# Optimization experiments

Hardware: AMD Instinct MI355X
Metric: run time of the kernel (lower is better)

## Reference

```python
import math
import jax
import jax.numpy as jnp
from jax import lax


D_MODEL = 1024
BATCH = 4
SEQ = 8192
DEPTH = 2

N_META = 16
BLOCK = 128
N_FRONT = BLOCK - N_META
ROPE_THETA = 500000.0
ROT_FRAC_DIV = 4
EPS = 1e-6
NEG_INF = -1e30
D_FF = 2816

DIFF_HEADS = 4
DIFF_HEAD_DIM = 64
DIFF_V_DIM = 2 * DIFF_HEAD_DIM
DIFF_EPS = 1e-5
MLA_HEADS = 4
MLA_NOPE = 128
MLA_ROPE = 64
MLA_V = 128
MLA_Q_RANK = 256
MLA_KV_RANK = 256
SWA_HEADS = 16
SWA_KV_HEADS = 2
SWA_GROUP = SWA_HEADS // SWA_KV_HEADS
SWA_HEAD_DIM = 64
WINDOW = 128

N_EVEN = (DEPTH + 1) // 2
N_ODD = DEPTH // 2

DIFF_QK_COLS = DIFF_HEADS * 2 * DIFF_HEAD_DIM
DIFF_V_COLS = DIFF_HEADS * DIFF_V_DIM
AB_SPLITS = (DIFF_QK_COLS,
             2 * DIFF_QK_COLS,
             2 * DIFF_QK_COLS + DIFF_V_COLS,
             2 * DIFF_QK_COLS + DIFF_V_COLS + MLA_Q_RANK,
             2 * DIFF_QK_COLS + DIFF_V_COLS + MLA_Q_RANK + MLA_KV_RANK)
AB_IN_COLS = AB_SPLITS[-1] + MLA_ROPE
AB_OUT_COLS = DIFF_V_COLS + MLA_HEADS * MLA_V
SWA_Q_COLS = SWA_HEADS * SWA_HEAD_DIM
SWA_KV_COLS = SWA_KV_HEADS * SWA_HEAD_DIM
SWA_IN_COLS = SWA_Q_COLS + 2 * SWA_KV_COLS


def rms_norm(x, g, eps=EPS):
    xf = x.astype(jnp.float32)
    y = xf * lax.rsqrt(jnp.mean(xf * xf, axis=-1, keepdims=True) + eps)
    return (y * g.astype(jnp.float32)).astype(x.dtype)


def rope_tables(pos, rot_dim):
    inv = ROPE_THETA ** (-jnp.arange(0, rot_dim, 2, dtype=jnp.float32) / rot_dim)
    ang = pos.astype(jnp.float32)[:, None] * inv[None, :]
    return jnp.cos(ang), jnp.sin(ang)


def apply_rope(x, cos, sin):
    half = x.shape[-1] // 2
    x1 = x[..., :half].astype(jnp.float32)
    x2 = x[..., half:].astype(jnp.float32)
    return jnp.concatenate([x1 * cos - x2 * sin, x2 * cos + x1 * sin], axis=-1).astype(x.dtype)


def partial_rope(x, cos, sin):
    r = x.shape[-1] // ROT_FRAC_DIV
    return jnp.concatenate([apply_rope(x[..., :r], cos, sin), x[..., r:]], axis=-1)


def swiglu(x, w_gate, w_up, w_down):
    return (jax.nn.silu(x @ w_gate) * (x @ w_up)) @ w_down


def to_blocks(a):
    b, l = a.shape[:2]
    return jnp.moveaxis(a.reshape((b, l // BLOCK, BLOCK) + a.shape[2:]), 1, 0)


def from_blocks(a):
    a = jnp.moveaxis(a, 0, 1)
    return a.reshape((a.shape[0], a.shape[1] * a.shape[2]) + a.shape[3:])


def causal_mask(q_idx, k_idx, k_valid):
    return (k_idx[None, :] <= q_idx[:, None]) & k_valid[None, :]


def diff_attention(q, k, v, lam, k_valid):
    L = q.shape[1]
    idx = jnp.arange(L)
    scale = DIFF_HEAD_DIM ** -0.5

    def block(args):
        qb, qi = args
        s = jnp.einsum('bqhcd,bkhcd->bhcqk', qb, k).astype(jnp.float32) * scale
        m = causal_mask(qi, idx, k_valid)
        p = jax.nn.softmax(jnp.where(m, s, NEG_INF), axis=-1)
        w = p[:, :, 0] - lam * p[:, :, 1]
        return jnp.einsum('bhqk,bkhe->bqhe', w.astype(v.dtype), v)

    return from_blocks(lax.map(block, (to_blocks(q), idx.reshape(-1, BLOCK))))


def mla_attention(qn, qr, kn, kr, v, k_valid):
    L = qn.shape[1]
    idx = jnp.arange(L)
    scale = (MLA_NOPE + MLA_ROPE) ** -0.5

    def block(args):
        qnb, qrb, qi = args
        s = (jnp.einsum('bqhd,bkhd->bhqk', qnb, kn)
             + jnp.einsum('bqhr,bkr->bhqk', qrb, kr)).astype(jnp.float32) * scale
        m = causal_mask(qi, idx, k_valid)
        p = jax.nn.softmax(jnp.where(m, s, NEG_INF), axis=-1)
        return jnp.einsum('bhqk,bkhe->bqhe', p.astype(v.dtype), v)

    return from_blocks(lax.map(block, (to_blocks(qn), to_blocks(qr), idx.reshape(-1, BLOCK))))


def swa_sink_attention(q, k, v, sinks, k_valid):
    L = q.shape[1]
    scale = SWA_HEAD_DIM ** -0.5
    kp = jnp.pad(k, ((0, 0), (BLOCK, 0), (0, 0), (0, 0)))
    vp = jnp.pad(v, ((0, 0), (BLOCK, 0), (0, 0), (0, 0)))
    validp = jnp.pad(k_valid, (BLOCK, 0))
    meta_k = k[:, N_FRONT:BLOCK]
    meta_v = v[:, N_FRONT:BLOCK]
    sink = sinks.reshape(SWA_KV_HEADS, SWA_GROUP)[None, :, :, None, None].astype(jnp.float32)
    band_off = jnp.arange(2 * BLOCK)
    q_off = jnp.arange(BLOCK)

    def block(args):
        qb, n = args
        start = n * BLOCK
        kb = lax.dynamic_slice_in_dim(kp, start, 2 * BLOCK, axis=1)
        vb = lax.dynamic_slice_in_dim(vp, start, 2 * BLOCK, axis=1)
        kvalid = lax.dynamic_slice_in_dim(validp, start, 2 * BLOCK, axis=0)
        q_idx = start + q_off
        k_idx = start - BLOCK + band_off
        keys = jnp.concatenate([meta_k, kb], axis=1)
        vals = jnp.concatenate([meta_v, vb], axis=1)
        s = jnp.einsum('bqhgd,bkhd->bhgqk', qb, keys).astype(jnp.float32) * scale
        dist = q_idx[:, None] - k_idx[None, :]
        is_meta = (k_idx >= N_FRONT) & (k_idx < BLOCK)
        band = kvalid[None, :] & (dist >= 0) & ((dist < WINDOW) | is_meta[None, :])
        extra = jnp.broadcast_to(n >= 2, (BLOCK, N_META))
        mask = jnp.concatenate([extra, band], axis=-1)
        s = jnp.where(mask, s, NEG_INF)
        m = jnp.maximum(jnp.max(s, axis=-1, keepdims=True), sink)
        e = jnp.exp(s - m)
        p = e / (jnp.sum(e, axis=-1, keepdims=True) + jnp.exp(sink - m))
        return jnp.einsum('bhgqk,bkhe->bqhge', p.astype(vals.dtype), vals)

    return from_blocks(lax.map(block, (to_blocks(q), jnp.arange(L // BLOCK))))


def ab_mixer(h, w_in, lq1, lk1, lq2, lk2, subln, q_norm, w_uq, kv_norm, w_ukv, w_out,
             lambda_init, cos_p, sin_p, cos_m, sin_m, k_valid):
    B, L, _ = h.shape
    proj = h @ w_in
    q_a, k_a, v_a, c_q, c_kv, k_r = jnp.split(proj, list(AB_SPLITS), axis=-1)
    q_a = partial_rope(q_a.reshape(B, L, DIFF_HEADS, 2, DIFF_HEAD_DIM), cos_p[:, None, None, :], sin_p[:, None, None, :])
    k_a = partial_rope(k_a.reshape(B, L, DIFF_HEADS, 2, DIFF_HEAD_DIM), cos_p[:, None, None, :], sin_p[:, None, None, :])
    v_a = v_a.reshape(B, L, DIFF_HEADS, DIFF_V_DIM)
    lam = (jnp.exp(jnp.sum(lq1.astype(jnp.float32) * lk1.astype(jnp.float32)))
           - jnp.exp(jnp.sum(lq2.astype(jnp.float32) * lk2.astype(jnp.float32))) + lambda_init)
    o_a = diff_attention(q_a, k_a, v_a, lam, k_valid)
    o_a = (rms_norm(o_a, subln, DIFF_EPS) * (1.0 - lambda_init)).reshape(B, L, DIFF_V_COLS)
    q_b = (rms_norm(c_q, q_norm) @ w_uq).reshape(B, L, MLA_HEADS, MLA_NOPE + MLA_ROPE)
    qn = q_b[..., :MLA_NOPE]
    qr = apply_rope(q_b[..., MLA_NOPE:], cos_m[:, None, :], sin_m[:, None, :])
    kv = (rms_norm(c_kv, kv_norm) @ w_ukv).reshape(B, L, MLA_HEADS, MLA_NOPE + MLA_V)
    kn = kv[..., :MLA_NOPE]
    v_b = kv[..., MLA_NOPE:]
    kr = apply_rope(k_r, cos_m, sin_m)
    o_b = mla_attention(qn, qr, kn, kr, v_b, k_valid).reshape(B, L, MLA_HEADS * MLA_V)
    return jnp.concatenate([o_a, o_b], axis=-1) @ w_out


def swa_mixer(h, w_qkv, b_qkv, sinks, w_out, b_out, cos_p, sin_p, k_valid):
    B, L, _ = h.shape
    proj = h @ w_qkv + b_qkv
    q, k, v = jnp.split(proj, [SWA_Q_COLS, SWA_Q_COLS + SWA_KV_COLS], axis=-1)
    q = partial_rope(q.reshape(B, L, SWA_HEADS, SWA_HEAD_DIM), cos_p[:, None, :], sin_p[:, None, :])
    k = partial_rope(k.reshape(B, L, SWA_KV_HEADS, SWA_HEAD_DIM), cos_p[:, None, :], sin_p[:, None, :])
    v = v.reshape(B, L, SWA_KV_HEADS, SWA_HEAD_DIM)
    q = q.reshape(B, L, SWA_KV_HEADS, SWA_GROUP, SWA_HEAD_DIM)
    o = swa_sink_attention(q, k, v, sinks, k_valid).reshape(B, L, SWA_Q_COLS)
    return o @ w_out + b_out


def setup_inputs(seed: int = 0) -> dict:
    key = jax.random.key(seed)
    ks = iter(jax.random.split(key, 40))

    def nrm(shape, scale):
        return jax.random.normal(next(ks), shape, jnp.float32) * scale

    def gain(shape):
        return 1.0 + nrm(shape, 0.02)

    D, F = D_MODEL, D_FF
    return {
        "x": nrm((BATCH, SEQ, D), 1.0),
        "meta_tokens": nrm((N_META, D), 1.0),
        "ffn1_norm": gain((DEPTH, D)),
        "ffn1_w_gate": nrm((DEPTH, D, F), D ** -0.5),
        "ffn1_w_up": nrm((DEPTH, D, F), D ** -0.5),
        "ffn1_w_down": nrm((DEPTH, F, D), F ** -0.5),
        "mix_norm": gain((DEPTH, D)),
        "ab_w_in": nrm((N_EVEN, D, AB_IN_COLS), D ** -0.5),
        "diff_lambda_q1": nrm((N_EVEN, DIFF_HEAD_DIM), 0.1),
        "diff_lambda_k1": nrm((N_EVEN, DIFF_HEAD_DIM), 0.1),
        "diff_lambda_q2": nrm((N_EVEN, DIFF_HEAD_DIM), 0.1),
        "diff_lambda_k2": nrm((N_EVEN, DIFF_HEAD_DIM), 0.1),
        "diff_subln": gain((N_EVEN, DIFF_V_DIM)),
        "mla_q_norm": gain((N_EVEN, MLA_Q_RANK)),
        "mla_w_uq": nrm((N_EVEN, MLA_Q_RANK, MLA_HEADS * (MLA_NOPE + MLA_ROPE)), MLA_Q_RANK ** -0.5),
        "mla_kv_norm": gain((N_EVEN, MLA_KV_RANK)),
        "mla_w_ukv": nrm((N_EVEN, MLA_KV_RANK, MLA_HEADS * (MLA_NOPE + MLA_V)), MLA_KV_RANK ** -0.5),
        "ab_w_out": nrm((N_EVEN, AB_OUT_COLS, D), AB_OUT_COLS ** -0.5),
        "swa_w_qkv": nrm((N_ODD, D, SWA_IN_COLS), D ** -0.5),
        "swa_b_qkv": nrm((N_ODD, SWA_IN_COLS), 0.02),
        "swa_sinks": nrm((N_ODD, SWA_HEADS), 0.5),
        "swa_w_out": nrm((N_ODD, SWA_Q_COLS, D), SWA_Q_COLS ** -0.5),
        "swa_b_out": nrm((N_ODD, D), 0.02),
        "ffn2_norm": gain((DEPTH, D)),
        "ffn2_w_gate": nrm((DEPTH, D, F), D ** -0.5),
        "ffn2_w_up": nrm((DEPTH, D, F), D ** -0.5),
        "ffn2_w_down": nrm((DEPTH, F, D), F ** -0.5),
        "final_norm": gain((D,)),
    }


def reference(x, meta_tokens, ffn1_norm, ffn1_w_gate, ffn1_w_up, ffn1_w_down, mix_norm,
              ab_w_in, diff_lambda_q1, diff_lambda_k1, diff_lambda_q2, diff_lambda_k2, diff_subln,
              mla_q_norm, mla_w_uq, mla_kv_norm, mla_w_ukv, ab_w_out,
              swa_w_qkv, swa_b_qkv, swa_sinks, swa_w_out, swa_b_out,
              ffn2_norm, ffn2_w_gate, ffn2_w_up, ffn2_w_down, final_norm):
    B = x.shape[0]
    meta = jnp.broadcast_to(meta_tokens[None].astype(x.dtype), (B, N_META, D_MODEL))
    h = jnp.concatenate([jnp.zeros((B, N_FRONT, D_MODEL), x.dtype), meta, x], axis=1)
    L = h.shape[1]
    idx = jnp.arange(L)
    k_valid = idx >= N_FRONT
    pos = jnp.maximum(idx - N_FRONT, 0)
    cos_p, sin_p = rope_tables(pos, DIFF_HEAD_DIM // ROT_FRAC_DIV)
    cos_m, sin_m = rope_tables(pos, MLA_ROPE)
    for l in range(DEPTH):
        h = h + 0.5 * swiglu(rms_norm(h, ffn1_norm[l]), ffn1_w_gate[l], ffn1_w_up[l], ffn1_w_down[l])
        hn = rms_norm(h, mix_norm[l])
        if l % 2 == 0:
            e = l // 2
            lambda_init = 0.8 - 0.6 * math.exp(-0.3 * l)
# ... rest of the reference not shown
```

## Files before the change

kernel.hip:

```cpp
#include <hip/hip_runtime.h>
#include <hip/hip_cooperative_groups.h>
#include <cstdio>
#include <cstdint>
#include <cmath>
namespace cg = cooperative_groups;
#ifndef MK_PER_PHASE
#define MK_PER_PHASE 0
#endif
#ifndef PROBE_MASK
#define PROBE_MASK 0u
#endif
#ifndef PROBE_N
#define PROBE_N 2
#endif
namespace pg8 {
#define PG8_LAS __attribute__((address_space(3)))
typedef unsigned short bf16_t;
typedef short bf16x8 __attribute__((ext_vector_type(8)));
typedef float f32x4 __attribute__((ext_vector_type(4)));
typedef unsigned u32x4 __attribute__((ext_vector_type(4)));
constexpr int BM = 256, BK = 64, HALF = 128, HTB = HALF * BK * 2  , STAGE_BYTES = 8 * HTB, NXCD = 8, WGM = 8;

__host__ __device__ __forceinline__ int lds_byte(int r, int c) { const int st = (r >> 4) * 2 + (c >> 5), rr = r & 15, cc = c & 31, ob = rr * 64 + cc * 2; return st * 1024 + (ob ^ (((ob >> 9) & 1) << 5)); }
__host__ __device__ __forceinline__ void stage_rc(int b, int& R, int& C) { const int st = b / 1024, sb = b % 1024, swz = sb ^ (((sb >> 9) & 1) << 5); R = (st >> 1) * 16 + swz / 64; C = (st & 1) * 32 + (swz % 64) / 2; }
// ... 251 lines not shown
#pragma unroll
            for (int m = 0; m < 4; ++m) {
                const int row = EPI_ROW(ai, m); if (m == 0) asm volatile("" ::: "memory");
                float ss = 0.f;
#pragma unroll
                for (int bj = 0; bj < 2; ++bj) {
                    const int c = u.pn * 256 + bj * 128 + wc * 32 + fq * 8;
                    float* hp = h + (size_t)row * D + c;
                    f32x4 h0 = __builtin_nontemporal_load((const f32x4*)hp), h1 = __builtin_nontemporal_load((const f32x4*)(hp + 4));
                    h0 += acc[ai][bj][m][0] * alpha; h1 += acc[ai][bj][m][1] * alpha;
                    if (bias) { h0 += *(const GAS f32x4*)(bias + c); h1 += *(const GAS f32x4*)(bias + c + 4); }
                    __builtin_nontemporal_store(h0, (f32x4*)hp); __builtin_nontemporal_store(h1, (f32x4*)(hp + 4));
                    *(u32x4*)(hb + (size_t)row * D + c) = pack8(h0, h1);
                    ss += (h0[0] * h0[0] + h0[1] * h0[1]) + (h0[2] * h0[2] + h0[3] * h0[3]) + (h1[0] * h1[0] + h1[1] * h1[1]) + (h1[2] * h1[2] + h1[3] * h1[3]);
                }
                ss += __shfl_xor(ss, 16); ss += __shfl_xor(ss, 32);
                if (fq == 0) atomicAdd(ssq_out + row, ss);
            }
    }
};

struct EpiWin {
    static constexpr bool PERM = true, AFTER_DRAIN = false;
    unsigned char* ws; float qscale;
    DI void operator()(AccRef acc, const pg8::Unit& u, int wr, int wc, int fr, int fq) const {
        const float* ssq = (const float*)(ws + WS_SSQ) + (size_t)1 * R; float* ssq_cq = (float*)(ws + WS_SSQ) + (size_t)7 * R; float* ssq_ckv = (float*)(ws + WS_SSQ) + (size_t)8 * R;
        bf16_t *QA = (bf16_t*)(ws + WS_QA), *KA = (bf16_t*)(ws + WS_KA), *VA = (bf16_t*)(ws + WS_VA), *CQ = (bf16_t*)(ws + WS_CQ), *CKV = (bf16_t*)(ws + WS_CKV), *KM = (bf16_t*)(ws + WS_KM);
        const float2* tabP = (const float2*)(ws + WS_TABP); const float2* tabM = (const float2*)(ws + WS_TABM);
        const int pn = u.pn;
#pragma unroll
        for (int ai = 0; ai < 2; ++ai)
#pragma unroll
            for (int m = 0; m < 4; ++m) {
                const int row = EPI_ROW(ai, m); asm volatile("" ::: "memory");
                const int pos = row_pos(row);
                const float rstd = rsqrtf(ssq[row] * (1.0f / D) + EPS);
                float ss = 0.f;
#pragma unroll
                for (int bj = 0; bj < 2; ++bj) {
                    const int cl = bj * 128 + wc * 32 + fq * 8;
                    f32x4 v0 = acc[ai][bj][m][0] * rstd, v1 = acc[ai][bj][m][1] * rstd;
                    if (pn < 4) {
                        if ((cl & 63) < 16) rope8(v0, v1, tabP + pos * 8 + ((cl & 63) >> 1));
                        if (pn < 2) { v0 *= qscale; v1 *= qscale; }
                        bf16_t* dst = (pn < 2 ? QA : KA) + (size_t)row * 512 + (pn & 1) * 256 + cl;
                        *(u32x4*)dst = pack8(v0, v1);
                    } else if (pn < 6) {
                        *(u32x4*)(VA + (size_t)row * 512 + (pn - 4) * 256 + cl) = pack8(v0, v1);
                    } else if (pn < 8) {
                        *(u32x4*)((pn == 6 ? CQ : CKV) + (size_t)row * 256 + cl) = pack8(v0, v1);
                        ss += (v0[0] * v0[0] + v0[1] * v0[1]) + (v0[2] * v0[2] + v0[3] * v0[3]) + (v1[0] * v1[0] + v1[1] * v1[1]) + (v1[2] * v1[2] + v1[3] * v1[3]);
                    } else if (cl < 64) {
                        rope8(v0, v1, tabM + pos * 32 + (cl >> 1));
                        const u32x4 w = pack8(v0, v1);
#pragma unroll
                        for (int hh = 0; hh < 4; ++hh) *(u32x4*)(KM + (size_t)row * 768 + hh * 192 + 128 + cl) = w;
                    }
                }
                if (pn == 6 || pn == 7) {
                    ss += __shfl_xor(ss, 16); ss += __shfl_xor(ss, 32);
                    if (fq == 0) atomicAdd((pn == 6 ? ssq_cq : ssq_ckv) + row, ss);
                }
            }
    }
};

struct EpiUq {
    static constexpr bool PERM = true, AFTER_DRAIN = false;
    unsigned char* ws; float qscale;
    DI void operator()(AccRef acc, const pg8::Unit& u, int wr, int wc, int fr, int fq) const {
        const float* ssq_cq = (const float*)(ws + WS_SSQ) + (size_t)7 * R; bf16_t* QM = (bf16_t*)(ws + WS_QM); const float2* tabM = (const float2*)(ws + WS_TABM);
#pragma unroll
        for (int ai = 0; ai < 2; ++ai)
#pragma unroll
            for (int m = 0; m < 4; ++m) {
                const int row = EPI_ROW(ai, m); asm volatile("" ::: "memory");
                const int pos = row_pos(row);
                const float rstd = rsqrtf(ssq_cq[row] * (1.0f / 256) + EPS);
#pragma unroll
                for (int bj = 0; bj < 2; ++bj) {
                    const int c = u.pn * 256 + bj * 128 + wc * 32 + fq * 8;
                    const int d = c % 192;
                    f32x4 v0 = acc[ai][bj][m][0] * rstd, v1 = acc[ai][bj][m][1] * rstd;
                    if (d >= 128) rope8(v0, v1, tabM + pos * 32 + ((d - 128) >> 1));
                    v0 *= qscale; v1 *= qscale;
                    *(u32x4*)(QM + (size_t)row * 768 + c) = pack8(v0, v1);
                }
            }
    }
};

struct EpiUkv {
    static constexpr bool PERM = true, AFTER_DRAIN = false;
    unsigned char* ws; unsigned char* outb;
    DI void operator()(AccRef acc, const pg8::Unit& u, int wr, int wc, int fr, int fq) const {
        const float* ssq_ckv = (const float*)(ws + WS_SSQ) + (size_t)8 * R; bf16_t* KM = (bf16_t*)(ws + WS_KM); bf16_t* VM = (bf16_t*)(outb + OUT_VM);
#pragma unroll
        for (int ai = 0; ai < 2; ++ai)
#pragma unroll
            for (int m = 0; m < 4; ++m) {
                const int row = EPI_ROW(ai, m); asm volatile("" ::: "memory");
                const float rstd = rsqrtf(ssq_ckv[row] * (1.0f / 256) + EPS);
                const int cl = wc * 32 + fq * 8;
                *(u32x4*)(KM + (size_t)row * 768 + u.pn * 192 + cl) = pack8(acc[ai][0][m][0] * rstd, acc[ai][0][m][1] * rstd);
                *(u32x4*)(VM + (size_t)row * 512 + u.pn * 128 + cl) = pack8(acc[ai][1][m][0] * rstd, acc[ai][1][m][1] * rstd);
            }
    }
};

struct EpiQkvS {
    static constexpr bool PERM = true, AFTER_DRAIN = false;
    unsigned char* ws; float qscale;
    DI void operator()(AccRef acc, const pg8::Unit& u, int wr, int wc, int fr, int fq) const {
        const float* ssq = (const float*)(ws + WS_SSQ) + (size_t)4 * R; const float* bias = (const float*)(ws + WS_BQKV); bf16_t *QS = (bf16_t*)(ws + WS_QS), *KS = (bf16_t*)(ws + WS_KS), *VS = (bf16_t*)(ws + WS_VS); const float2* tabP = (const float2*)(ws + WS_TABP);
        const int pn = u.pn;
#pragma unroll
        for (int ai = 0; ai < 2; ++ai)
#pragma unroll
            for (int m = 0; m < 4; ++m) {
                const int row = EPI_ROW(ai, m); asm volatile("" ::: "memory");
                const int pos = row_pos(row);
                const float rstd = rsqrtf(ssq[row] * (1.0f / D) + EPS);
#pragma unroll
                for (int bj = 0; bj < 2; ++bj) {
                    const int cl = bj * 128 + wc * 32 + fq * 8, c = pn * 256 + cl;
                    f32x4 v0 = acc[ai][bj][m][0] * rstd + *(const f32x4*)(bias + c), v1 = acc[ai][bj][m][1] * rstd + *(const f32x4*)(bias + c + 4);
                    const bool isv = (pn == 4 && bj == 1);
                    if (!isv && (cl & 63) < 16) rope8(v0, v1, tabP + pos * 8 + ((cl & 63) >> 1));
                    if (pn < 4) { v0 *= qscale; v1 *= qscale; *(u32x4*)(QS + (size_t)row * 1024 + c) = pack8(v0, v1); }
                    else if (bj == 0) *(u32x4*)(KS + (size_t)row * 128 + cl) = pack8(v0, v1);
                    else *(u32x4*)(VS + (size_t)row * 128 + (cl - 128)) = pack8(v0, v1);
                }
            }
    }
};
#define MFMA32(a, b, c) __builtin_amdgcn_mfma_f32_32x32x16_bf16((a), (b), (c), 0, 0, 0)
typedef short v4i16_t __attribute__((ext_vector_type(4)));
DI s16x4 tr_read(const LAS unsigned char* p) { return __builtin_bit_cast(s16x4, __builtin_amdgcn_ds_read_tr16_b64_v4i16((LAS v4i16_t*)p)); }
DI float xhalf_max(float v) { auto rr = __builtin_amdgcn_permlane32_swap(__float_as_uint(v), __float_as_uint(v), false, false); return fmaxf(__uint_as_float(rr[0]), __uint_as_float(rr[1])); }
DI float xhalf_sum(float v) { auto rr = __builtin_amdgcn_permlane32_swap(__float_as_uint(v), __float_as_uint(v), false, false); return __uint_as_float(rr[0]) + __uint_as_float(rr[1]); }
DI float max3f(float a, float b, float c) { float r; asm("v_max3_f32 %0, %1, %2, %3" : "=v"(r) : "v"(a), "v"(b), "v"(c)); return r; }
DI int crow(int i, int h) { return (i & 3) + 8 * (i >> 2) + 4 * h; }

template <int DQK, int DV, int KP, int VP, bool MASKED, class MaskF>
DI void attn_tile(const LAS unsigned char* Ks, const LAS unsigned char* Vs, const bf16x8 (&qf)[DQK / 16], f32x16 (&o)[DV / 32], float& m, float& l, int lane, const MaskF& allowed) {
    const int r = lane & 31, h = lane >> 5;
    f32x16 s0, s1;
#pragma unroll
    for (int i = 0; i < 16; ++i) { s0[i] = 0.f; s1[i] = 0.f; }
    const LAS unsigned char* kb = Ks + r * KP + h * 16;
    __builtin_amdgcn_s_setprio(1);
#pragma unroll
    for (int ks = 0; ks < DQK / 16; ++ks) {
        if (ks == 6) asm volatile("" ::: "memory");
        const bf16x8 a0 = *(const LAS bf16x8*)(kb + ks * 32);
        const bf16x8 a1 = *(const LAS bf16x8*)(kb + 32 * KP + ks * 32);
        s0 = MFMA32(a0, qf[ks], s0); s1 = MFMA32(a1, qf[ks], s1);
    }
    __builtin_amdgcn_s_setprio(0);
    constexpr bool PFV = (DQK <= 64);
    const int q4 = (lane & 15) >> 2, p4 = lane & 3, blk = (lane >> 4) & 1;
    const LAS unsigned char* vb = Vs + (4 * h + q4) * VP + (16 * blk + 4 * p4) * 2;
    bf16x8 vcur[DV / 32];
    if (PFV) {
#pragma unroll
        for (int dt = 0; dt < DV / 32; ++dt) { const s16x4 lo = tr_read(vb + dt * 64), hi = tr_read(vb + 8 * VP + dt * 64); vcur[dt] = __builtin_shufflevector(lo, hi, 0, 1, 2, 3, 4, 5, 6, 7); }
    }
    asm volatile("" ::: "memory");
    if (MASKED) {
#pragma unroll
        for (int i = 0; i < 16; ++i) { const int k0 = crow(i, h); if (!allowed(k0)) s0[i] = NEGBIG; if (!allowed(32 + k0)) s1[i] = NEGBIG; }
    }
    float mxa = max3f(s0[0], s0[1], s1[0]), mxb = max3f(s0[2], s0[3], s1[1]);
    mxa = max3f(mxa, s1[2], s1[3]);
#pragma unroll
    for (int i = 4; i < 16; i += 4) { mxa = max3f(mxa, s0[i], s0[i + 1]); mxb = max3f(mxb, s0[i + 2], s0[i + 3]); mxa = max3f(mxa, s1[i], s1[i + 1]); mxb = max3f(mxb, s1[i + 2], s1[i + 3]); }
    const float mx = xhalf_max(fmaxf(mxa, mxb));
    const float mn = (mx > m + 8.0f) ? mx : m;
    if (__builtin_amdgcn_ballot_w64(mn != m) != 0ull) {
        const float alpha = __builtin_amdgcn_exp2f(m - mn);
        l *= alpha;
#pragma unroll
        for (int dt = 0; dt < DV / 32; ++dt) o[dt] *= alpha;
        m = mn;
    }
    float ps0 = 0.f, ps1 = 0.f;
#pragma unroll
    for (int i = 0; i < 16; ++i) { s0[i] = __builtin_amdgcn_exp2f(s0[i] - mn); s1[i] = __builtin_amdgcn_exp2f(s1[i] - mn); ps0 += s0[i]; ps1 += s1[i]; }
    l += ps0 + ps1;
    bf16x8 pb[4];
#pragma unroll
    for (int s = 0; s < 2; ++s) {
        u32x4 w0, w1;
        w0.x = pk_bf16(s0[8 * s + 0], s0[8 * s + 1]); w0.y = pk_bf16(s0[8 * s + 2], s0[8 * s + 3]); w0.z = pk_bf16(s0[8 * s + 4], s0[8 * s + 5]); w0.w = pk_bf16(s0[8 * s + 6], s0[8 * s + 7]);
        w1.x = pk_bf16(s1[8 * s + 0], s1[8 * s + 1]); w1.y = pk_bf16(s1[8 * s + 2], s1[8 * s + 3]); w1.z = pk_bf16(s1[8 * s + 4], s1[8 * s + 5]); w1.w = pk_bf16(s1[8 * s + 6], s1[8 * s + 7]);
        pb[s] = __builtin_bit_cast(bf16x8, w0); pb[2 + s] = __builtin_bit_cast(bf16x8, w1);
    }
    __builtin_amdgcn_s_setprio(1);
#pragma unroll
    for (int g = 0; g < 4; ++g) {
        bf16x8 vnext[DV / 32];
        if (PFV) {
            if (g < 3) {
#pragma unroll
                for (int dt = 0; dt < DV / 32; ++dt) { const s16x4 lo = tr_read(vb + (16 * (g + 1)) * VP + dt * 64), hi = tr_read(vb + (16 * (g + 1) + 8) * VP + dt * 64); vnext[dt] = __builtin_shufflevector(lo, hi, 0, 1, 2, 3, 4, 5, 6, 7); }
            }
            asm volatile("" ::: "memory");
        } else {
            asm volatile("" ::: "memory");
#pragma unroll
            for (int dt = 0; dt < DV / 32; ++dt) { const s16x4 lo = tr_read(vb + (16 * g) * VP + dt * 64), hi = tr_read(vb + (16 * g + 8) * VP + dt * 64); vcur[dt] = __builtin_shufflevector(lo, hi, 0, 1, 2, 3, 4, 5, 6, 7); }
        }
#pragma unroll
        for (int dt = 0; dt < DV / 32; ++dt) o[dt] = MFMA32(vcur[dt], pb[g], o[dt]);
        if (PFV && g < 3) {
#pragma unroll
            for (int dt = 0; dt < DV / 32; ++dt) vcur[dt] = vnext[dt];
        }
    }
    __builtin_amdgcn_s_setprio(0);
}

template <int NCH, int N>
DI void tile_load(u32x4 (&reg)[N], const bf16_t* src  , int pitch, int tid) {
#pragma unroll
    for (int i = 0; i < N; ++i) { const int c = tid + 512 * i, key = c / NCH, part = c % NCH; const unsigned off = (unsigned)(key * pitch + part * 8) * 2u;
        reg[i] = *(const u32x4*)((const unsigned char*)src + off); }
}
template <int NCH, int N, int PB>
DI void tile_store(const u32x4 (&reg)[N], LAS unsigned char* buf, int tid) {
#pragma unroll
    for (int i = 0; i < N; ++i) { const int c = tid + 512 * i, key = c / NCH, part = c % NCH; *(LAS u32x4*)(buf + key * PB + part * 16) = reg[i]; }
}

template <int DQK, int DV>
DI void causal_attn(LAS unsigned char* lds, const bf16_t* Qp, int qpitch, const bf16_t* Kp, int kpitch, const bf16_t* Vp, int vpitch, int q0, f32x16 (&o)[DV / 32], int tid) {
    constexpr int KP = DQK * 2 + 16, VP = DV * 2 + 64, KBUF = 64 * KP, VBUF = 64 * VP;
    constexpr int KCH = DQK / 8, VCH = DV / 8, KN = 64 * KCH / 512, VN = 64 * VCH / 512;
    LAS unsigned char* Kb = lds; LAS unsigned char* Vb = lds + 2 * KBUF;
    const int lane = tid & 63, w = tid >> 6, r = lane & 31, h = lane >> 5, qw = q0 + 32 * w;
    const int qtrue = qw + r, qrow = qtrue < 0 ? 0 : (qtrue > LROW - 1 ? LROW - 1 : qtrue);
    bf16x8 qf[DQK / 16];
#pragma unroll
    for (int ks = 0; ks < DQK / 16; ++ks) qf[ks] = *(const bf16x8*)(Qp + (size_t)qrow * qpitch + ks * 16 + h * 8);
    float m = NEGBIG, l = 0.f;
#pragma unroll
    for (int dt = 0; dt < DV / 32; ++dt)
#pragma unroll
        for (int i = 0; i < 16; ++i) o[dt][i] = 0.f;
    const int qlast = (q0 + 255 > LROW - 1) ? LROW - 1 : q0 + 255, ktend = qlast >> 6;
    const bool wactive = (qw + 31 >= NFRONT);
    u32x4 kreg[KN], vreg[VN];
    tile_load<KCH, KN>(kreg, Kp + (size_t)64 * kpitch, kpitch, tid); tile_load<VCH, VN>(vreg, Vp + (size_t)64 * vpitch, vpitch, tid);
    tile_store<KCH, KN, KP>(kreg, Kb, tid); tile_store<VCH, VN, VP>(vreg, Vb, tid);
    __syncthreads();
    int cur = 0;
    for (int kt = 1; kt <= ktend; ++kt) {
        if (kt < ktend) { tile_load<KCH, KN>(kreg, Kp + (size_t)(64 * (kt + 1)) * kpitch, kpitch, tid); tile_load<VCH, VN>(vreg, Vp + (size_t)(64 * (kt + 1)) * vpitch, vpitch, tid); }
        if (wactive && 64 * kt <= qw + 31) {
            const LAS unsigned char* Ks = Kb + cur * KBUF; const LAS unsigned char* Vs = Vb + cur * VBUF;
            const int k64 = 64 * kt;
            auto allowed = [&](int slot) { const int kg = k64 + slot; return kg <= qtrue && kg >= NFRONT; };
            if (k64 + 63 > qw || kt == 1) attn_tile<DQK, DV, KP, VP, true>(Ks, Vs, qf, o, m, l, lane, allowed);
            else attn_tile<DQK, DV, KP, VP, false>(Ks, Vs, qf, o, m, l, lane, allowed);
        }
        if (kt < ktend) { tile_store<KCH, KN, KP>(kreg, Kb + (cur ^ 1) * KBUF, tid); tile_store<VCH, VN, VP>(vreg, Vb + (cur ^ 1) * VBUF, tid); }
        __syncthreads();
        cur ^= 1;
    }
    l = xhalf_sum(l);
    const float inv = 1.0f / l;
#pragma unroll
    for (int dt = 0; dt < DV / 32; ++dt) o[dt] *= inv;
}

template <int NDT>
DI void store_oT(bf16_t* dst, const f32x16 (&o)[NDT], int h, bool zero) {
#pragma unroll
    for (int dt = 0; dt < NDT; ++dt)
#pragma unroll
        for (int g = 0; g < 4; ++g) {
            u32x2 w; w.x = pk_bf16(o[dt][4 * g], o[dt][4 * g + 1]); w.y = pk_bf16(o[dt][4 * g + 2], o[dt][4 * g + 3]);
            if (zero) { w.x = 0u; w.y = 0u; }
            *(u32x2*)(dst + 32 * dt + 8 * g + 4 * h) = w;
        }
}

struct AttnL0 { const bf16_t *QA, *KA, *VA, *QM, *KM, *VM; bf16_t* OAB; gcf subln; float lam; };

DI void attn_unit_diff(LAS unsigned char* lds, const AttnL0& A, int b, int hh, int t, int tid) {
    const int lane = tid & 63, w = tid >> 6, r = lane & 31, h = lane >> 5, q0 = 256 * t - 128, qtrue = q0 + 32 * w + r;
    const size_t rb = (size_t)b * LROW;
    const bf16_t* Vp = A.VA + rb * 512 + hh * 128;
    LAS unsigned* o1s = (LAS unsigned*)(lds + 61440) + tid;
    {
        f32x16 o1[4];
        causal_attn<64, 128>(lds, A.QA + rb * 512 + hh * 128 + 64, 512, A.KA + rb * 512 + hh * 128 + 64, 512, Vp, 512, q0, o1, tid);
#pragma unroll
        for (int dt = 0; dt < 4; ++dt)
#pragma unroll
            for (int i = 0; i < 8; ++i) o1s[(dt * 8 + i) * 512] = pk_bf16(o1[dt][2 * i], o1[dt][2 * i + 1]);
    }
    f32x16 o[4];
    causal_attn<64, 128>(lds, A.QA + rb * 512 + hh * 128, 512, A.KA + rb * 512 + hh * 128, 512, Vp, 512, q0, o, tid);
    float ss = 0.f;
#pragma unroll
    for (int dt = 0; dt < 4; ++dt)
#pragma unroll
        for (int i = 0; i < 8; ++i) {
            const unsigned pw = o1s[(dt * 8 + i) * 512];
            const float x0 = o[dt][2 * i] - A.lam * bf_lo(pw), x1 = o[dt][2 * i + 1] - A.lam * bf_hi(pw);
            o[dt][2 * i] = x0; o[dt][2 * i + 1] = x1; ss += x0 * x0 + x1 * x1;
        }
    ss = xhalf_sum(ss);
    const float rs = rsqrtf(ss * (1.0f / 128) + 1e-5f) * 0.8f;
#pragma unroll
    for (int dt = 0; dt < 4; ++dt)
#pragma unroll
        for (int g = 0; g < 4; ++g) { const f32x4 sg = *(const GAS f32x4*)(A.subln + 32 * dt + 8 * g + 4 * h);
#pragma unroll
            for (int e = 0; e < 4; ++e) o[dt][4 * g + e] *= rs * sg[e]; }
    if (qtrue >= 0 && qtrue < LROW) store_oT<4>(A.OAB + (rb + qtrue) * 1024 + hh * 128, o, h, qtrue < NFRONT);
}
DI void attn_unit_mla(LAS unsigned char* lds, const AttnL0& A, int b, int hh, int t, int tid) {
    const int lane = tid & 63, w = tid >> 6, r = lane & 31, h = lane >> 5, q0 = 256 * t - 128, qtrue = q0 + 32 * w + r;
    const size_t rb = (size_t)b * LROW;
    f32x16 o[4];
    causal_attn<192, 128>(lds, A.QM + rb * 768 + hh * 192, 768, A.KM + rb * 768 + hh * 192, 768, A.VM + rb * 512 + hh * 128, 512, q0, o, tid);
    if (qtrue >= 0 && qtrue < LROW) store_oT<4>(A.OAB + (rb + qtrue) * 1024 + 512 + hh * 128, o, h, qtrue < NFRONT);
}

struct AttnL1 { const bf16_t *QS, *KS, *VS; bf16_t* OS; gcf sinks; };
DI void attn_unit_swa(LAS unsigned char* lds, const AttnL1& A, int b, int kvh, int n, int tid) {
    constexpr int KP = 144, VP = 192, NROW = 320;
    LAS unsigned char* Kb = lds; LAS unsigned char* Vb = lds + NROW * KP;
    const size_t rb = (size_t)b * LROW;
    for (int c = tid; c < NROW * 8; c += 512) {
        const int j = c >> 3, part = c & 7;
        int gr = (j < 256) ? 128 * (n - 1) + j : ((j < 272) ? NFRONT + (j - 256) : -1);
        u32x4 kv = {0u, 0u, 0u, 0u}, vv = {0u, 0u, 0u, 0u};
        if (gr >= 0) { kv = *(const u32x4*)(A.KS + (rb + gr) * 128 + kvh * 64 + part * 8); vv = *(const u32x4*)(A.VS + (rb + gr) * 128 + kvh * 64 + part * 8); }
        *(LAS u32x4*)(Kb + j * KP + part * 16) = kv; *(LAS u32x4*)(Vb + j * VP + part * 16) = vv;
    }
    __syncthreads();
    const int lane = tid & 63, g = tid >> 6, r = lane & 31, h = lane >> 5, head = kvh * 8 + g;
    const float sink = A.sinks[head] * LOG2E;
    for (int j = 0; j < 4; ++j) {
        const int qtrue = 128 * n + 32 * j + r;
        bf16x8 qf[4];
#pragma unroll
        for (int ks = 0; ks < 4; ++ks) qf[ks] = *(const bf16x8*)(A.QS + (rb + qtrue) * 1024 + head * 64 + ks * 16 + h * 8);
        float m = sink, l = (h == 0) ? 1.0f : 0.0f;
        f32x16 o[2];
#pragma unroll
        for (int dt = 0; dt < 2; ++dt)
#pragma unroll
            for (int i = 0; i < 16; ++i) o[dt][i] = 0.f;
        const int tb0 = (j < 2) ? 0 : 1;
        for (int tb = tb0; tb < tb0 + 3; ++tb) {
            const int kbase = 128 * (n - 1) + 64 * tb;
            auto allowed = [&](int slot) { const int kg = kbase + slot; return kg <= qtrue && kg >= NFRONT && (kg < 128 || qtrue - kg < 128); };
            attn_tile<64, 64, KP, VP, true>(Kb + 64 * tb * KP, Vb + 64 * tb * VP, qf, o, m, l, lane, allowed);
        }
        if (n >= 2) {
            auto allowed = [&](int slot) { return slot < 16; };
            attn_tile<64, 64, KP, VP, true>(Kb + 256 * KP, Vb + 256 * VP, qf, o, m, l, lane, allowed);
        }
        l = xhalf_sum(l);
        const float inv = 1.0f / l;
#pragma unroll
        for (int dt = 0; dt < 2; ++dt) o[dt] *= inv;
        store_oT<2>(A.OS + (rb + qtrue) * 1024 + head * 64, o, h, qtrue < NFRONT);
    }
    __syncthreads();
}
DI int srccol(int kind, int nd) {
    if (kind == 1) return 128 * (nd >> 8) + (nd & 127);
    if (kind == 2) { if (nd < 1024) return (nd & ~63) + permP(nd & 63); if (nd < 2048) return nd; if (nd < 2112) return 2048 + permM(nd - 2048); return -1; }
    if (kind == 3) { const int hh = nd / 192, d = nd % 192; return hh * 192 + (d < 128 ? d : 128 + permM(d - 128)); }
    if (kind == 4) { if (nd < 1152) return (nd & ~63) + permP(nd & 63); return nd; }
    return nd;
}
DI void wt_item(gcf W, int ldw, int nsrc, int Kdim, int k0, int n0, int kind, gcf gain, bf16_t* WT, LAS float* scr, int lane) {
    const int sbase = (kind == 1) ? 128 * (n0 >> 8) : n0;
    const int c4 = (lane & 31) * 4;
    const bool okc = sbase + c4 < nsrc;
    f32x4 v[16];
#pragma unroll
    for (int i = 0; i < 16; ++i) {
        const int kk = 2 * i + (lane >> 5);
        v[i] = (f32x4){0.f, 0.f, 0.f, 0.f};
        if (okc) v[i] = *(const GAS f32x4*)(W + (size_t)(k0 + kk) * ldw + sbase + c4);
    }
#pragma unroll
    for (int i = 0; i < 16; ++i) {
        const int kk = 2 * i + (lane >> 5);
        if (gain) v[i] *= gain[k0 + kk];
        *(LAS f32x4*)(scr + kk * 132 + c4) = v[i];
    }
    asm volatile("s_waitcnt lgkmcnt(0)" ::: "memory");
    const int kq = lane >> 4;
#pragma unroll
    for (int j = 0; j < 8; ++j) {
        const int n = (lane & 15) + 16 * j;
        const int sc = srccol(kind, n0 + n);
        u32x4 o = {0u, 0u, 0u, 0u};
        if (sc >= 0) { const LAS float* s = scr + (8 * kq) * 132 + (sc - sbase);
            o.x = pk_bf16(s[0 * 132], s[1 * 132]); o.y = pk_bf16(s[2 * 132], s[3 * 132]); o.z = pk_bf16(s[4 * 132], s[5 * 132]); o.w = pk_bf16(s[6 * 132], s[7 * 132]); }
        *(u32x4*)(WT + (size_t)(n0 + n) * Kdim + k0 + 8 * kq) = o;
    }
    asm volatile("s_waitcnt lgkmcnt(0)" ::: "memory");
}
constexpr int I_GU = 32 * 44, I_DN = 88 * 8, I_FFN = I_GU + I_DN, I_WIN = 32 * 18, I_UQ = 8 * 6, I_UKV = 8 * 8, I_WO = 32 * 8, I_QKV = 32 * 10;
constexpr int W_ITEMS_L0 = 2 * I_FFN + I_WIN + I_UQ + I_UKV + I_WO, W_ITEMS = W_ITEMS_L0 + 2 * I_FFN + I_QKV + I_WO;
DI void convert_weights(unsigned char* ws, LAS unsigned char* lds, int tid, int it_lo, int it_hi, int gw, int NGW) {
    const int lane = tid & 63, wave = tid >> 6;
    LAS float* scr = (LAS float*)(lds + wave * 16896);
    bf16_t* WB = (bf16_t*)(ws + WS_W);
    for (int it = it_lo + gw; it < it_hi; it += NGW) {
        int r = it, lyr = 0;
        if (r >= W_ITEMS_L0) { r -= W_ITEMS_L0; lyr = 1; }
        if (r < 2 * I_FFN) {
            const int f = r / I_FFN, fi = 2 * lyr + f; r %= I_FFN;
            if (r < I_GU) {
                const int kb = r / 44, n0 = (r % 44) * 128;
                gcf W = (((n0 & 255) < 128) ? (f ? INP(24) : INP(3)) : (f ? INP(25) : INP(4))) + (size_t)lyr * D * FF;
                wt_item(W, FF, FF, D, kb * 32, n0, 1, (f ? INP(23) : INP(2)) + lyr * D, WB + WOFF_FFN + (size_t)fi * (W_GU + W_DN), scr, lane);
            } else {
                r -= I_GU;
                wt_item((f ? INP(26) : INP(5)) + (size_t)lyr * FF * D, D, D, FF, (r / 8) * 32, (r % 8) * 128, 0, nullptr, WB + WOFF_FFN + (size_t)fi * (W_GU + W_DN) + W_GU, scr, lane);
            }
            continue;
        }
        r -= 2 * I_FFN;
        if (lyr == 0) {
            if (r < I_WIN) { wt_item(INP(7), 2112, 2112, D, (r / 18) * 32, (r % 18) * 128, 2, INP(6), WB + WOFF_WIN, scr, lane); continue; } r -= I_WIN;
            if (r < I_UQ) { wt_item(INP(14), 768, 768, 256, (r / 6) * 32, (r % 6) * 128, 3, INP(13), WB + WOFF_UQ, scr, lane); continue; } r -= I_UQ;
            if (r < I_UKV) { wt_item(INP(16), 1024, 1024, 256, (r / 8) * 32, (r % 8) * 128, 0, INP(15), WB + WOFF_UKV, scr, lane); continue; } r -= I_UKV;
            wt_item(INP(17), 1024, 1024, D, (r / 8) * 32, (r % 8) * 128, 0, nullptr, WB + WOFF_WO0, scr, lane);
        } else {
            if (r < I_QKV) { wt_item(INP(18), 1280, 1280, D, (r / 10) * 32, (r % 10) * 128, 4, INP(6) + D, WB + WOFF_QKV, scr, lane); continue; } r -= I_QKV;
            wt_item(INP(21), 1024, 1024, D, (r / 8) * 32, (r % 8) * 128, 0, nullptr, WB + WOFF_WO1, scr, lane);
        }
    }
}

DI void prologue(const Args& a, LAS unsigned char* lds, int tid) {
    const int lane = tid & 63, wave = tid >> 6;
    const int gt = blockIdx.x * 512 + tid, nthr = gridDim.x * 512;
    const int gw = blockIdx.x * 8 + wave, NGW = gridDim.x * 8;
    float* ssq = (float*)(a.ws + WS_SSQ);
    for (int i = gt; i < 8 * R; i += nthr) ssq[R + i] = 0.f;
    if (gt < 256) ((unsigned*)(a.ws + WS_CTL))[gt] = 0u;
    {
        float2* tabP = (float2*)(a.ws + WS_TABP); float2* tabM = (float2*)(a.ws + WS_TABM);
        for (int e = gt; e < NPOS * 40; e += nthr) {
            const int pos = e / 40, i = e % 40;
            const double ex = (i < 8) ? (double)(2 * i) / 16.0 : (double)(2 * (i - 8)) / 64.0;
            const double inv = exp2(-ex * 18.931568569324174);
            double rev = (double)pos * inv * 0.15915494309189535;
            rev -= floor(rev);
            const float f = (float)rev;
            const float2 cs = make_float2(__builtin_amdgcn_cosf(f), __builtin_amdgcn_sinf(f));
            if (i < 8) tabP[pos * 8 + i] = cs; else tabM[pos * 32 + (i - 8)] = cs;
        }
    }
    { float* bp = (float*)(a.ws + WS_BQKV); gcf bq = INP(19); for (int i = gt; i < NQKV; i += nthr) bp[i] = bq[srccol(4, i)]; }
    {
        float* H = (float*)(a.ws + WS_H); bf16_t* HB = (bf16_t*)(a.ws + WS_HB);
        for (int row = gw; row < R; row += NGW) {
            const int b = row / LROW, i = row % LROW;
            gcf src = (i < NFRONT) ? nullptr : (i < 128 ? INP(1) + (size_t)(i - NFRONT) * D : INP(0) + ((size_t)b * SEQ + (i - 128)) * D);
            float s = 0.f;
#pragma unroll
            for (int j = 0; j < 4; ++j) {
                f32x4 v = {0.f, 0.f, 0.f, 0.f};
                if (src) v = *(const GAS f32x4*)(src + 256 * j + 4 * lane);
                *(f32x4*)(H + (size_t)row * D + 256 * j + 4 * lane) = v;
                u32x2 w; w.x = pk_bf16(v[0], v[1]); w.y = pk_bf16(v[2], v[3]);
                *(u32x2*)(HB + (size_t)row * D + 256 * j + 4 * lane) = w;
                s += (v[0] * v[0] + v[1] * v[1]) + (v[2] * v[2] + v[3] * v[3]);
            }
            s = wave_sum(s);
            if (lane == 0) ssq[row] = s;
        }
    }
    convert_weights(a.ws, lds, tid, 0, W_ITEMS_L0, gw, NGW);
}

__global__ void __launch_bounds__(512, 2) fwd(Args a) {
    extern __shared__ __attribute__((aligned(16))) unsigned char lds_raw[];
    LAS unsigned char* lds = (LAS unsigned char*)lds_raw;
    volatile LAS unsigned* misc = (volatile LAS unsigned*)(lds + LDS_MISC);
    cg::grid_group grid = cg::this_grid();
    int tid = threadIdx.x, bid = blockIdx.x;
    unsigned char* ws = a.ws;
#define ssq ((float*)(ws + WS_SSQ))
#define H ((float*)(ws + WS_H))
#define HB ((bf16_t*)(ws + WS_HB))
#define ACT ((bf16_t*)(ws + WS_ACT))
#define WB ((bf16_t*)(ws + WS_W))
#define tabP ((const float2*)(ws + WS_TABP))
#define tabM ((const float2*)(ws + WS_TABM))
#define QA ((bf16_t*)(ws + WS_QA))
#define KA ((bf16_t*)(ws + WS_KA))
#define VA ((bf16_t*)(ws + WS_VA))
#define QM ((bf16_t*)(ws + WS_QM))
#define CQ ((bf16_t*)(ws + WS_CQ))
#define CKV ((bf16_t*)(ws + WS_CKV))
#define KM ((bf16_t*)(ws + WS_KM))
#define OAB ((bf16_t*)((unsigned char*)a.out + OUT_OAB))
#define VM ((bf16_t*)((unsigned char*)a.out + OUT_VM))
#define QS ((bf16_t*)(ws + WS_QS))
#define KS ((bf16_t*)(ws + WS_KS))
#define VS ((bf16_t*)(ws + WS_VS))
#define OS ((bf16_t*)(ws + WS_OS))
    const int lo = a.ph_lo, hi = a.ph_hi;
#define IN(k) (lo <= (k) && (k) < hi)
#define REPS(k)
#define SEAM(k) do { if (IN(k) && IN((k) + 1)) grid.sync(); } while (0)
#define RUN_GEMM(EpiT, E, Aptr, Bptr, N_, K_) do { int k_rt = (K_); asm volatile("" : "+s"(k_rt)); pg8::Gemm g{(Aptr), (Bptr), R, (N_), k_rt}; pg8::StaticOrder S; S.init(R, (N_), (int)gridDim.x, bid); \
        pg8::gemm_phase<EpiT, pg8::StaticOrder, true, true>(lds, g, S, (E)); } while (0)

#define LAUNDER_TID() do { tid = threadIdx.x; asm volatile("" : "+v"(tid)); { size_t z_ = 0; asm volatile("" : "+s"(z_)); ws = a.ws + z_; } bid = blockIdx.x; asm volatile("" : "+s"(bid)); } while (0)
    if (IN(0)) { LAUNDER_TID(); REPS(0) { prologue(a, lds, tid); __syncthreads(); } }
    SEAM(0);
    int ph = 1;
    for (int l = 0; l < 2; ++l) {
        const bf16_t* Wgu1 = WB + WOFF_FFN + (size_t)(2 * l) * (W_GU + W_DN);
        if (IN(ph)) { LAUNDER_TID(); EpiSwiglu E{ws, 3 * l}; REPS(ph) RUN_GEMM(EpiSwiglu, E, HB, Wgu1, 5632, D); }
        SEAM(ph); ++ph;
        if (IN(ph)) { LAUNDER_TID(); EpiResid E{ws, 3 * l + 1, 0, 0.5f}; RUN_GEMM(EpiResid, E, ACT, Wgu1 + W_GU, D, FF);
            if (l == 0) {
                const int b0 = gridDim.x > 16 ? 8 : 0, nbk = (int)gridDim.x - b0;
                if (bid >= b0) convert_weights(ws, lds, tid, W_ITEMS_L0, W_ITEMS, (bid - b0) * 8 + (tid >> 6), nbk * 8);
            } }
        SEAM(ph); ++ph;
        if (l == 0) {
            if (IN(ph)) { LAUNDER_TID(); EpiWin E{ws, 0.125f * LOG2E}; RUN_GEMM(EpiWin, E, HB, WB + WOFF_WIN, NWIN, D); }
            SEAM(ph); ++ph;
            if (IN(ph)) { LAUNDER_TID();
                REPS(ph) { EpiUq E{ws, 0.07216878364870322f * LOG2E}; RUN_GEMM(EpiUq, E, CQ, WB + WOFF_UQ, NUQ, 256); }
                REPS(ph) { EpiUkv E{ws, (unsigned char*)a.out}; RUN_GEMM(EpiUkv, E, CKV, WB + WOFF_UKV, NUKV, 256); }
            }
            SEAM(ph); ++ph;
            if (IN(ph)) { LAUNDER_TID();
                LAUNDER_TID();
                if (tid < 64) {
                    const float s1 = wave_sum(INP(8)[tid] * INP(9)[tid]), s2 = wave_sum(INP(10)[tid] * INP(11)[tid]);
                    if (tid == 0) misc[1] = __float_as_uint(__expf(s1) - __expf(s2) + 0.2f);
                }
                __syncthreads();
                AttnL0 A{QA, KA, VA, QM, KM, VM, OAB, INP(12), __uint_as_float(misc[1])};
                unsigned* qctr = (unsigned*)(ws + WS_CTL);
                REPS(ph) {
                for (;;) {
                    if (tid == 0) misc[0] = atomicAdd(qctr, 1u);
                    __syncthreads();
                    const unsigned idx = misc[0];
                    __syncthreads();
                    if (idx >= 33u * 16u) break;
                    const int t = 32 - (int)(idx >> 4), rem = idx & 15;
                    attn_unit_diff(lds, A, rem & 3, rem >> 2, t, tid);
                }
                asm volatile("" ::: "memory");
                for (;;) {
                    if (tid == 0) misc[0] = atomicAdd(qctr + 64, 1u);
                    __syncthreads();
                    const unsigned idx = misc[0];
                    __syncthreads();
                    if (idx >= 33u * 16u) break;
                    const int t = 32 - (int)(idx >> 4), rem = idx & 15;
                    attn_unit_mla(lds, A, rem & 3, rem >> 2, t, tid);
                }
                }
            }
            SEAM(ph); ++ph;
            if (IN(ph)) { LAUNDER_TID(); EpiResid E{ws, 2, 0, 1.0f}; RUN_GEMM(EpiResid, E, OAB, WB + WOFF_WO0, D, D); }
            SEAM(ph); ++ph;
        } else {
            if (IN(ph)) { LAUNDER_TID(); EpiQkvS E{ws, 0.125f * LOG2E}; RUN_GEMM(EpiQkvS, E, HB, WB + WOFF_QKV, NQKV, D); }
            SEAM(ph); ++ph;
            if (IN(ph)) { LAUNDER_TID();
                LAUNDER_TID();
                AttnL1 A{QS, KS, VS, OS, INP(20)};
                REPS(ph) for (int u = bid; u < NB * 2 * 65; u += gridDim.x) { const int b = u / 130, rem = u % 130; attn_unit_swa(lds, A, b, rem / 65, rem % 65, tid); }
            }
            SEAM(ph); ++ph;
            if (IN(ph)) { LAUNDER_TID(); EpiResid E{ws, 5, 1, 1.0f}; RUN_GEMM(EpiResid, E, OS, WB + WOFF_WO1, D, D); }
            SEAM(ph); ++ph;
        }
        const bf16_t* Wgu2 = WB + WOFF_FFN + (size_t)(2 * l + 1) * (W_GU + W_DN);
        if (IN(ph)) { LAUNDER_TID(); EpiSwiglu E{ws, 3 * l + 2}; REPS(ph) RUN_GEMM(EpiSwiglu, E, HB, Wgu2, 5632, D); }
        SEAM(ph); ++ph;
        if (IN(ph)) { LAUNDER_TID(); EpiResid E{ws, 3 * l + 3, 0, 0.5f}; RUN_GEMM(EpiResid, E, ACT, Wgu2 + W_GU, D, FF); }
        SEAM(ph); ++ph;
    }
    if (IN(ph)) { LAUNDER_TID();
        LAUNDER_TID();
        const int lane = tid & 63, gw = bid * 8 + (tid >> 6), NGW = gridDim.x * 8;
        gcf gf = INP(27);
        REPS(ph) for (int s = gw; s < NB * SEQ; s += NGW) {
            const int row = (s / SEQ) * LROW + 128 + (s % SEQ);
            const float rstd = rsqrtf(ssq[(size_t)6 * R + row] * (1.0f / D) + EPS);
#pragma unroll
            for (int j = 0; j < 4; ++j) {
                const f32x4 v = *(const f32x4*)(H + (size_t)row * D + 256 * j + 4 * lane), gg = *(const GAS f32x4*)(gf + 256 * j + 4 * lane);
                *(f32x4*)(a.out + (size_t)s * D + 256 * j + 4 * lane) = v * rstd * gg;
            }
        }
    }
}
constexpr int NPH = 17;

extern "C" void kernel_launch(void* const* d_in, const int* in_sizes, int n_in, void* d_out, int out_size, void* d_ws, size_t ws_size, hipStream_t stream) {
    static int grid = 0;
    if (grid == 0) {
        if (n_in != 28 || out_size != NB * SEQ * D || ws_size < WS_END) { fprintf(stderr, "kernel_launch: unexpected problem (n_in %d out %d ws %zu)\n", n_in, out_size, ws_size); grid = -1; return; }
        int dev = 0, cus = 0, per = 0;
        (void)hipGetDevice(&dev); (void)hipDeviceGetAttribute(&cus, hipDeviceAttributeMultiprocessorCount, dev);
        (void)hipFuncSetAttribute((const void*)fwd, hipFuncAttributeMaxDynamicSharedMemorySize, LDS_BYTES);
        (void)hipOccupancyMaxActiveBlocksPerMultiprocessor(&per, (const void*)fwd, 512, LDS_BYTES);
        (void)hipGetLastError();
        grid = cus > 0 ? cus : 256;
    }
    if (grid < 0) return;
    Args a{};
    for (int i = 0; i < 28; ++i) a.in[i] = (const float*)d_in[i];
    a.out = (float*)d_out; a.ws = (unsigned char*)d_ws;
#if MK_PER_PHASE
    for (int p = 0; p < NPH; ++p) {
        const int reps = ((PROBE_MASK >> p) & 1u) ? PROBE_N : 1;
        for (int r = 0; r < reps; ++r) {
            if (p == 5 && r > 0) (void)hipMemsetAsync(d_ws, 0, 1024, stream);
            a.ph_lo = p; a.ph_hi = p + 1; hipLaunchKernelGGL(fwd, dim3(grid), dim3(512), LDS_BYTES, stream, a);
        }
    }
#else
    a.ph_lo = 0; a.ph_hi = NPH;
    void* args[] = {&a};
    hipError_t e = hipLaunchCooperativeKernel((const void*)fwd, dim3(grid), dim3(512), args, LDS_BYTES, stream);
    if (e != hipSuccess) fprintf(stderr, "cooperative launch failed: %s (grid %d)\n", hipGetErrorString(e), grid);
#endif
}
```

Measured before the change: 4.789 ms.

## Replace cooperative grid.sync with hierarchical per-XCD atomic barrier

Introduces a two-level barrier: workgroups first synchronize within their XCD via per-XCD counters, then one representative per XCD joins a top-level counter, replacing cg grid.sync for every phase seam except the first in the full-run path. The barrier state is zeroed in the prologue, and each block registers its XCD after phase 0. This targets grid-wide synchronization latency and cross-XCD atomic traffic at the many phase seams, at the cost of custom spin/timeout logic that could hang or break memory ordering if the counts are wrong. It also changes where the compiler memory barriers sit in the attention QK loop.

```diff
diff --git a/kernel.hip b/kernel.hip
--- a/kernel.hip
+++ b/kernel.hip
@@ -427,7 +427,7 @@
     __builtin_amdgcn_s_setprio(1);
 #pragma unroll
     for (int ks = 0; ks < DQK / 16; ++ks) {
-        if (ks == 6) asm volatile("" ::: "memory");
+        if ((ks & 3) == 0 && ks) asm volatile("" ::: "memory");
         const bf16x8 a0 = *(const LAS bf16x8*)(kb + ks * 32);
         const bf16x8 a1 = *(const LAS bf16x8*)(kb + 32 * KP + ks * 32);
         s0 = MFMA32(a0, qf[ks], s0); s1 = MFMA32(a1, qf[ks], s1);
@@ -649,6 +649,74 @@
     }
     __syncthreads();
 }
+#define XB_TMO      128
+#define XB_XCNT(j)  (256  + 64 * (j))
+#define XB_XSUB(j)  (1280 + 64 * (j))
+#define XB_XGEN(j)  (2304 + 64 * (j))
+#define XB_TOP      3328
+#define XB_TOPGEN   3392
+#define XCD_BAR_WORDS 3456
+#define XB_SPIN_CAP (1u << 18)
+
+__device__ __forceinline__ unsigned xb_ld(unsigned* p)              { return __hip_atomic_load(p, __ATOMIC_RELAXED, __HIP_MEMORY_SCOPE_AGENT); }
+__device__ __forceinline__ unsigned xb_add(unsigned* p, unsigned v) { return __hip_atomic_fetch_add(p, v, __ATOMIC_RELAXED, __HIP_MEMORY_SCOPE_AGENT); }
+__device__ __forceinline__ unsigned xb_xcc_id() { return (unsigned)__builtin_amdgcn_s_getreg((3 << 11) | 20) & 0xFu; }
+#define XB_SPIN(cond, bar) do { unsigned _sp = 0; while (cond) { __builtin_amdgcn_s_sleep(1); \
+    if ((++_sp & 255u) == 0u) { if (xb_ld(&(bar)[XB_TMO])) break; if (_sp > XB_SPIN_CAP) { atomicAdd(&(bar)[XB_TMO], 1u); break; } } } } while (0)
+
+struct XcdBarrier {
+    unsigned* bar; unsigned x;
+    volatile LAS unsigned* st;
+};
+
+__device__ __forceinline__ XcdBarrier xcd_barrier_post(unsigned* bar, volatile LAS unsigned* st) {
+    XcdBarrier b; b.bar = bar; b.x = xb_xcc_id(); b.st = st;
+    if (threadIdx.x == 0) (void)xb_add(&bar[XB_XCNT(b.x)], 1u);
+    return b;
+}
+__device__ __forceinline__ void xcd_barrier_complete(unsigned* bar, unsigned x, unsigned& nloc, unsigned& nx) {
+    const unsigned G = gridDim.x * gridDim.y * gridDim.z;
+    unsigned sum, cnt, mine, sp = 0u;
+    for (;;) {
+        sum = 0u; cnt = 0u; mine = 0u;
+#pragma unroll
+        for (unsigned j = 0; j < 16; ++j) { const unsigned c = xb_ld(&bar[XB_XCNT(j)]); sum += c; cnt += (c > 0u) ? 1u : 0u; mine = (j == x) ? c : mine; }
+        if (sum == G) break;
+        __builtin_amdgcn_s_sleep(1);
+        if ((++sp & 255u) == 0u) { if (xb_ld(&bar[XB_TMO])) break; if (sp > XB_SPIN_CAP) { atomicAdd(&bar[XB_TMO], 1u); break; } }
+    }
+    nloc = mine > 0u ? mine : 1u; nx = cnt > 0u ? cnt : 1u;
+}
+
+__device__ __forceinline__ void xcd_barrier(const XcdBarrier& b) {
+    asm volatile("s_waitcnt vmcnt(0)" ::: "memory");
+    __syncthreads();
+    if (threadIdx.x == 0) {
+        unsigned* bar = b.bar;
+        __builtin_amdgcn_s_waitcnt(0);
+        unsigned nloc = b.st[0], nx = b.st[1];
+        if (nloc == 0u) { xcd_barrier_complete(bar, b.x, nloc, nx); b.st[0] = nloc; b.st[1] = nx; }
+        const unsigned old = xb_add(&bar[XB_XSUB(b.x)], 1u);
+        const unsigned gen = old / nloc;
+        if (old + 1u == (gen + 1u) * nloc) {
+            __builtin_amdgcn_fence(__ATOMIC_RELEASE, "agent");
+            asm volatile("s_waitcnt vmcnt(0)" ::: "memory");
+            const unsigned og = xb_add(&bar[XB_TOP], 1u);
+            const unsigned tg = og / nx;
+            if (og + 1u == (tg + 1u) * nx) xb_add(&bar[XB_TOPGEN], 1u);
+            else XB_SPIN(xb_ld(&bar[XB_TOPGEN]) == tg, bar);
+            __builtin_amdgcn_fence(__ATOMIC_ACQUIRE, "agent");
+            xb_add(&bar[XB_XGEN(b.x)], 1u);
+            asm volatile("s_waitcnt vmcnt(0)" ::: "memory");
+        } else {
+            XB_SPIN(xb_ld(&bar[XB_XGEN(b.x)]) == gen, bar);
+            __builtin_amdgcn_fence(__ATOMIC_ACQUIRE, "agent");
+            asm volatile("s_waitcnt vmcnt(0)" ::: "memory");
+        }
+    }
+    __syncthreads();
+}
+
 DI int srccol(int kind, int nd) {
     if (kind == 1) return 128 * (nd >> 8) + (nd & 127);
     if (kind == 2) { if (nd < 1024) return (nd & ~63) + permP(nd & 63); if (nd < 2048) return nd; if (nd < 2112) return 2048 + permM(nd - 2048); return -1; }
@@ -727,6 +795,7 @@
     float* ssq = (float*)(a.ws + WS_SSQ);
     for (int i = gt; i < 8 * R; i += nthr) ssq[R + i] = 0.f;
     if (gt < 256) ((unsigned*)(a.ws + WS_CTL))[gt] = 0u;
+    for (int i = gt; i < XCD_BAR_WORDS; i += nthr) ((unsigned*)(a.ws + WS_CTL))[4096 + i] = 0u;
     {
         float2* tabP = (float2*)(a.ws + WS_TABP); float2* tabM = (float2*)(a.ws + WS_TABM);
         for (int e = gt; e < NPOS * 40; e += nthr) {
@@ -763,11 +832,15 @@
     convert_weights(a.ws, lds, tid, 0, W_ITEMS_L0, gw, NGW);
 }
 
+constexpr int NPH_ = 17;
 __global__ void __launch_bounds__(512, 2) fwd(Args a) {
     extern __shared__ __attribute__((aligned(16))) unsigned char lds_raw[];
     LAS unsigned char* lds = (LAS unsigned char*)lds_raw;
     volatile LAS unsigned* misc = (volatile LAS unsigned*)(lds + LDS_MISC);
     cg::grid_group grid = cg::this_grid();
+    volatile LAS unsigned* xst = (volatile LAS unsigned*)(lds + 147392);
+    if (threadIdx.x == 0) { xst[0] = 0u; xst[1] = 0u; }
+    __syncthreads();
     int tid = threadIdx.x, bid = blockIdx.x;
     unsigned char* ws = a.ws;
 #define ssq ((float*)(ws + WS_SSQ))
@@ -793,13 +866,14 @@
     const int lo = a.ph_lo, hi = a.ph_hi;
 #define IN(k) (lo <= (k) && (k) < hi)
 #define REPS(k)
-#define SEAM(k) do { if (IN(k) && IN((k) + 1)) grid.sync(); } while (0)
+#define SEAM(k) do { if (IN(k) && IN((k) + 1)) { if ((k) == 0 || !(lo == 0 && hi == NPH_)) grid.sync(); else { XcdBarrier xb_; xb_.bar = (unsigned*)(a.ws + WS_CTL) + 4096; xb_.x = xb_xcc_id(); xb_.st = xst; xcd_barrier(xb_); } } } while (0)
 #define RUN_GEMM(EpiT, E, Aptr, Bptr, N_, K_) do { int k_rt = (K_); asm volatile("" : "+s"(k_rt)); pg8::Gemm g{(Aptr), (Bptr), R, (N_), k_rt}; pg8::StaticOrder S; S.init(R, (N_), (int)gridDim.x, bid); \
         pg8::gemm_phase<EpiT, pg8::StaticOrder, true, true>(lds, g, S, (E)); } while (0)
 
 #define LAUNDER_TID() do { tid = threadIdx.x; asm volatile("" : "+v"(tid)); { size_t z_ = 0; asm volatile("" : "+s"(z_)); ws = a.ws + z_; } bid = blockIdx.x; asm volatile("" : "+s"(bid)); } while (0)
     if (IN(0)) { LAUNDER_TID(); REPS(0) { prologue(a, lds, tid); __syncthreads(); } }
     SEAM(0);
+    if (lo == 0 && hi == NPH_) (void)xcd_barrier_post((unsigned*)(a.ws + WS_CTL) + 4096, xst);
     int ph = 1;
     for (int l = 0; l < 2; ++l) {
         const bf16_t* Wgu1 = WB + WOFF_FFN + (size_t)(2 * l) * (W_GU + W_DN);
```

New measurement: 4.549 ms. 5.0% less time.
